# Performance work log

Hardware: AMD Instinct MI355X
Metric: run time of the kernel (lower is better)

The kernel has to match this reference:

```python
import math
import jax
import jax.numpy as jnp
from jax import lax

D_MODEL = 2048
BATCH = 2
SEQ = 4096
DEPTH = 4

GRID_W = 64
CTX_LEN = 256
N_MIXERS = 3
N_MOD = 9
NORM_EPS = 1e-6
ROPE_THETA = 10000.0
NEG_INF = -1e30
D_FF = 5504
A_HEAD_DIM = 128
A_HEADS = D_MODEL // A_HEAD_DIM
A_KV_HEADS = 4
A_GROUP = A_HEADS // A_KV_HEADS
A_Q_WIDTH = A_HEADS * A_HEAD_DIM
A_KV_WIDTH = A_KV_HEADS * A_HEAD_DIM
A_WINDOW = 128
A_BLOCK = 128
B_CHUNK = 128
B_WIDTH = 3 * D_MODEL
B_GROUPS = 8
B_GROUP_W = B_WIDTH // B_GROUPS
C_HEAD_DIM = 128
C_HEADS = D_MODEL // (2 * C_HEAD_DIM)
C_WIDTH = C_HEADS * 2 * C_HEAD_DIM
C_BLOCK = 128

N_A = len(range(0, DEPTH, N_MIXERS))
N_B = len(range(1, DEPTH, N_MIXERS))
N_C = len(range(2, DEPTH, N_MIXERS))


def rms_norm(x, g, eps=NORM_EPS):
    xf = x.astype(jnp.float32)
    y = xf * lax.rsqrt(jnp.mean(xf * xf, axis=-1, keepdims=True) + eps)
    return (y * g.astype(jnp.float32)).astype(x.dtype)


def layer_norm(x, g, b, eps=NORM_EPS):
    xf = x.astype(jnp.float32)
    mu = jnp.mean(xf, axis=-1, keepdims=True)
    xc = xf - mu
    y = xc * lax.rsqrt(jnp.mean(xc * xc, axis=-1, keepdims=True) + eps)
    return (y * g.astype(jnp.float32) + b.astype(jnp.float32)).astype(x.dtype)


def axial_rope(n_tokens, head_dim):
    rows = n_tokens // GRID_W
    row = jnp.repeat(jnp.arange(rows, dtype=jnp.float32), GRID_W)
    col = jnp.tile(jnp.arange(GRID_W, dtype=jnp.float32), rows)
    axis_dim = head_dim // 2
    inv = ROPE_THETA ** (-jnp.arange(0, axis_dim, 2, dtype=jnp.float32) / axis_dim)
    ang = jnp.concatenate([row[:, None] * inv, col[:, None] * inv], axis=-1)
    return jnp.cos(ang), jnp.sin(ang)


def apply_rope(x, cos, sin):
    xr = x.reshape(*x.shape[:-1], -1, 2)
    x0, x1 = xr[..., 0], xr[..., 1]
    c = cos[:, None, :].astype(x.dtype)
    s = sin[:, None, :].astype(x.dtype)
    return jnp.stack([x0 * c - x1 * s, x0 * s + x1 * c], axis=-1).reshape(x.shape)


def swiglu(h, w_in, w_out):
    g, u = jnp.split(h @ w_in, 2, axis=-1)
    return (jax.nn.silu(g) * u) @ w_out


def _pre(t, g, m, s):
    return rms_norm(t, g[2 * s]) * (1 + m[:, :, 3 * s + 1]) + m[:, :, 3 * s]


def _post(y, g, m, s):
    return m[:, :, 3 * s + 2] * rms_norm(y, g[2 * s + 1])


def _band(t):
    b, s = t.shape[:2]
    nb = s // A_BLOCK
    tp = jnp.pad(t, ((0, 0), (A_BLOCK, A_BLOCK), (0, 0), (0, 0)))
    tp = tp.reshape(b, nb + 2, A_BLOCK, *t.shape[2:])
    return jnp.concatenate([tp[:, :-2], tp[:, 1:-1], tp[:, 2:]], axis=2)


def window_gqa(h, hc, w_in, w_out, sink, cos, sin, need_ctx):
    b, s, _ = h.shape
    L = hc.shape[1]
    nb = s // A_BLOCK
    scale = A_HEAD_DIM ** -0.5

    def proj(t):
        T = t.shape[1]
        q, k, v = jnp.split(t @ w_in, [A_Q_WIDTH, A_Q_WIDTH + A_KV_WIDTH], axis=-1)
        return (q.reshape(b, T, A_HEADS, A_HEAD_DIM),
                k.reshape(b, T, A_KV_HEADS, A_HEAD_DIM),
                v.reshape(b, T, A_KV_HEADS, A_HEAD_DIM))

    q, k, v = proj(h)
    qc, kc, vc = proj(hc)
    q = apply_rope(q, cos, sin)
    k = apply_rope(k, cos, sin)
    qb = q.reshape(b, nb, A_BLOCK, A_KV_HEADS, A_GROUP, A_HEAD_DIM)
    kb, vb = _band(k), _band(v)
    qpos = jnp.arange(nb)[:, None, None] * A_BLOCK + jnp.arange(A_BLOCK)[None, :, None]
    kpos = (jnp.arange(nb)[:, None, None] - 1) * A_BLOCK + jnp.arange(3 * A_BLOCK)[None, None, :]
    valid = (jnp.abs(kpos - qpos) <= A_WINDOW) & (kpos >= 0) & (kpos < s)
    s_band = jnp.einsum('bnqkgd,bnmkd->bnkgqm', qb, kb).astype(jnp.float32) * scale
    s_band = jnp.where(valid[None, :, None, None], s_band, NEG_INF)
    s_ctx = jnp.einsum('bnqkgd,blkd->bnkgql', qb, kc).astype(jnp.float32) * scale
    sink_l = jnp.broadcast_to(sink.reshape(A_KV_HEADS, A_GROUP, 1, 1).astype(jnp.float32), s_ctx.shape[:-1] + (1,))
    p = jax.nn.softmax(jnp.concatenate([sink_l, s_ctx, s_band], axis=-1), axis=-1).astype(v.dtype)
    o = (jnp.einsum('bnkgql,blkd->bnqkgd', p[..., 1:1 + L], vc)
         + jnp.einsum('bnkgqm,bnmkd->bnqkgd', p[..., 1 + L:], vb))
    y = o.reshape(b, s, A_Q_WIDTH) @ w_out
    yc = None
    if need_ctx:
        qg = qc.reshape(b, L, A_KV_HEADS, A_GROUP, A_HEAD_DIM)
        sc = jnp.einsum('blkgd,bmkd->bkglm', qg, kc).astype(jnp.float32) * scale
        sink_c = jnp.broadcast_to(sink.reshape(A_KV_HEADS, A_GROUP, 1, 1).astype(jnp.float32), sc.shape[:-1] + (1,))
        pc = jax.nn.softmax(jnp.concatenate([sink_c, sc], axis=-1), axis=-1)[..., 1:].astype(vc.dtype)
        oc = jnp.einsum('bkglm,bmkd->blkgd', pc, vc)
        yc = oc.reshape(b, L, A_Q_WIDTH) @ w_out
    return y, yc


def chunk_mlp(t, w_in, vn_g, vn_b, w_s, b_s, w_out):
    b, T, _ = t.shape
    u, v = jnp.split(jax.nn.gelu(t @ w_in), 2, axis=-1)
    v = layer_norm(v, vn_g, vn_b)
    v = v.reshape(b, T // B_CHUNK, B_CHUNK, B_GROUPS, B_GROUP_W)
    v = jnp.einsum('gpq,bnqgc->bnpgc', w_s, v) + b_s.T[:, :, None]
    return (u * v.reshape(b, T, B_WIDTH)) @ w_out


def diff_attn(h, hc, w_in, w_out, lq1, lk1, lq2, lk2, subln_g, lam_init, cos, sin, need_ctx):
    b, s, _ = h.shape
    L = hc.shape[1]
    nb = s // C_BLOCK
    scale = C_HEAD_DIM ** -0.5
    lam = (jnp.exp(jnp.sum(lq1.astype(jnp.float32) * lk1.astype(jnp.float32)))
           - jnp.exp(jnp.sum(lq2.astype(jnp.float32) * lk2.astype(jnp.float32))) + lam_init)

    def proj(t):
        T = t.shape[1]
        q, k, v = jnp.split(t @ w_in, 3, axis=-1)
        return (q.reshape(b, T, C_HEADS, 2, C_HEAD_DIM),
                k.reshape(b, T, C_HEADS, 2, C_HEAD_DIM),
                v.reshape(b, T, C_HEADS, 2 * C_HEAD_DIM))

    def rope2(t):
        return apply_rope(t.reshape(b, s, 2 * C_HEADS, C_HEAD_DIM), cos, sin).reshape(t.shape)

    def finish(o):
        o = rms_norm(o, subln_g) * (1 - lam_init)
        return o.reshape(o.shape[0], o.shape[1], C_WIDTH) @ w_out

    q, k, v = proj(h)
    qc, kc, vc = proj(hc)
    q, k = rope2(q), rope2(k)
    qblocks = jnp.moveaxis(q.reshape(b, nb, C_BLOCK, C_HEADS, 2, C_HEAD_DIM), 1, 0)

    def block(qb):
        s_ctx = jnp.einsum('bqhcd,bkhcd->bhcqk', qb, kc).astype(jnp.float32) * scale
        s_lat = jnp.einsum('bqhcd,bkhcd->bhcqk', qb, k).astype(jnp.float32) * scale
        p = jax.nn.softmax(jnp.concatenate([s_ctx, s_lat], axis=-1), axis=-1)
        a = (p[:, :, 0] - lam * p[:, :, 1]).astype(v.dtype)
        return (jnp.einsum('bhqk,bkhe->bqhe', a[..., :L], vc)
                + jnp.einsum('bhqk,bkhe->bqhe', a[..., L:], v))

    o = lax.map(block, qblocks)
    o = jnp.moveaxis(o, 0, 1).reshape(b, s, C_HEADS, 2 * C_HEAD_DIM)
    y = finish(o)
    yc = None
    if need_ctx:
        sc = jnp.einsum('bqhcd,bkhcd->bhcqk', qc, kc).astype(jnp.float32) * scale
        pc = jax.nn.softmax(sc, axis=-1)
        ac = (pc[:, :, 0] - lam * pc[:, :, 1]).astype(vc.dtype)
        yc = finish(jnp.einsum('bhqk,bkhe->bqhe', ac, vc))
    return y, yc


def setup_inputs(seed: int = 0) -> dict:
    key = jax.random.key(seed)
    ks = jax.random.split(key, 32)
    D = D_MODEL

    def nrm(k, shape, s):
        return jax.random.normal(k, shape, jnp.float32) * s

    return {
        'x': nrm(ks[0], (BATCH, SEQ, D), 1.0),
        'c': nrm(ks[1], (BATCH, D), 1.0),
        'ctx': nrm(ks[2], (BATCH, CTX_LEN, D), 1.0),
        'c_ctx': nrm(ks[3], (D,), 1.0),
        'ada_w': nrm(ks[4], (DEPTH, D, N_MOD * D), 0.5 * D ** -0.5),
        'ada_b': nrm(ks[5], (DEPTH, N_MOD * D), 0.01),
        'norm_g': 1.0 + nrm(ks[6], (DEPTH, 6, D), 0.02),
        'ffn_w_in': nrm(ks[7], (DEPTH, 2, D, 2 * D_FF), D ** -0.5),
        'ffn_w_out': nrm(ks[8], (DEPTH, 2, D_FF, D), D_FF ** -0.5),
        'a_w_in': nrm(ks[9], (N_A, D, A_Q_WIDTH + 2 * A_KV_WIDTH), D ** -0.5),
        'a_w_out': nrm(ks[10], (N_A, A_Q_WIDTH, D), A_Q_WIDTH ** -0.5),
        'a_sink': nrm(ks[11], (N_A, A_HEADS), 1.0),
        'b_w_in': nrm(ks[12], (N_B, D, 2 * B_WIDTH), D ** -0.5),
        'b_vnorm_g': 1.0 + nrm(ks[13], (N_B, B_WIDTH), 0.02),
        'b_vnorm_b': nrm(ks[14], (N_B, B_WIDTH), 0.02),
        'b_ws': nrm(ks[15], (N_B, B_GROUPS, B_CHUNK, B_CHUNK), B_CHUNK ** -0.5),
        'b_bs': 1.0 + nrm(ks[16], (N_B, B_GROUPS, B_CHUNK), 0.1),
        'b_w_out': nrm(ks[17], (N_B, B_WIDTH, D), B_WIDTH ** -0.5),
        'c_w_in': nrm(ks[18], (N_C, D, 3 * C_WIDTH), D ** -0.5),
        'c_w_out': nrm(ks[19], (N_C, C_WIDTH, D), C_WIDTH ** -0.5),
        'c_lq1': nrm(ks[20], (N_C, C_HEAD_DIM), 0.1),
        'c_lk1': nrm(ks[21], (N_C, C_HEAD_DIM), 0.1),
        'c_lq2': nrm(ks[22], (N_C, C_HEAD_DIM), 0.1),
        'c_lk2': nrm(ks[23], (N_C, C_HEAD_DIM), 0.1),
        'c_subln_g': 1.0 + nrm(ks[24], (N_C, 2 * C_HEAD_DIM), 0.02),
    }


def reference(x, c, ctx, c_ctx, ada_w, ada_b, norm_g, ffn_w_in, ffn_w_out,
              a_w_in, a_w_out, a_sink,
              b_w_in, b_vnorm_g, b_vnorm_b, b_ws, b_bs, b_w_out,
              c_w_in, c_w_out, c_lq1, c_lk1, c_lq2, c_lk2, c_subln_g):
    b, s, d = x.shape
    cos, sin = axial_rope(s, A_HEAD_DIM)
    for i in range(DEPTH):
        kind, j = i % N_MIXERS, i // N_MIXERS
        ctx_live = i < DEPTH - 1
        ctx_read = ctx_live or kind != 1
        g = norm_g[i]
        m = (jax.nn.silu(c) @ ada_w[i] + ada_b[i]).reshape(b, 1, N_MOD, d)
        x = x + 0.5 * _post(swiglu(_pre(x, g, m, 0), ffn_w_in[i, 0], ffn_w_out[i, 0]), g, m, 0)
        hc = None
        if ctx_read:
            mc = (jax.nn.silu(c_ctx) @ ada_w[i] + ada_b[i]).reshape(1, 1, N_MOD, d)
            ctx = ctx + 0.5 * _post(swiglu(_pre(ctx, g, mc, 0), ffn_w_in[i, 0], ffn_w_out[i, 0]), g, mc, 0)
            hc = _pre(ctx, g, mc, 1)
        h = _pre(x, g, m, 1)
        if kind == 0:
            y, yc = window_gqa(h, hc, a_w_in[j], a_w_out[j], a_sink[j], cos, sin, ctx_live)
        elif kind == 1:
            y = chunk_mlp(h, b_w_in[j], b_vnorm_g[j], b_vnorm_b[j], b_ws[j], b_bs[j], b_w_out[j])
            yc = chunk_mlp(hc, b_w_in[j], b_vnorm_g[j], b_vnorm_b[j], b_ws[j], b_bs[j], b_w_out[j]) if ctx_live else None
        else:
            lam_init = 0.8 - 0.6 * math.exp(-0.3 * i)
            y, yc = diff_attn(h, hc, c_w_in[j], c_w_out[j], c_lq1[j], c_lk1[j], c_lq2[j], c_lk2[j],
                              c_subln_g[j], lam_init, cos, sin, ctx_live)
        x = x + _post(y, g, m, 1)
# ... rest of the reference not shown
```

## Files before the change

kernel.hip:

```cpp
#include <hip/hip_runtime.h>
#include <cstdio>
#include <cstdint>
#include <cmath>

#ifndef PROBE_ID
#define PROBE_ID 0
#endif
#ifndef MK_PER_PHASE
#define MK_PER_PHASE 0
#endif

namespace pg8 {
#define PG8_LAS __attribute__((address_space(3)))
typedef unsigned short bf16_t;
typedef short bf16x8 __attribute__((ext_vector_type(8)));
typedef float f32x4 __attribute__((ext_vector_type(4)));
typedef unsigned u32x4 __attribute__((ext_vector_type(4)));
__device__ __forceinline__ int opaque_tid() { int t = threadIdx.x; asm volatile("" : "+v"(t)); return t; }
constexpr int BM = 256, BK = 64, HALF = 128, HTB = HALF * BK * 2  , STAGE_BYTES = 8 * HTB, NXCD = 8, WGM = 8;

__host__ __device__ __forceinline__ int lds_byte(int r, int c) { const int st = (r >> 4) * 2 + (c >> 5), rr = r & 15, cc = c & 31, ob = rr * 64 + cc * 2; return st * 1024 + (ob ^ (((ob >> 9) & 1) << 5)); }
__host__ __device__ __forceinline__ void stage_rc(int b, int& R, int& C) { const int st = b / 1024, sb = b % 1024, swz = sb ^ (((sb >> 9) & 1) << 5); R = (st >> 1) * 16 + swz / 64; C = (st & 1) * 32 + (swz % 64) / 2; }
__host__ __device__ __forceinline__ int perm32(int rho) { const int n = rho >> 4, i = rho & 15; return 8 * (i >> 2) + 4 * n + (i & 3); }

// ... 446 lines not shown

struct XcdBarrier {
    unsigned* bar; unsigned x;
    volatile LAS unsigned* st;
};

__device__ __forceinline__ XcdBarrier xcd_barrier_post(unsigned* bar, volatile LAS unsigned* st) {
    XcdBarrier b; b.bar = bar; b.x = xb_xcc_id(); b.st = st;
    if (threadIdx.x == 0) (void)xb_add(&bar[XB_XCNT(b.x)], 1u);
    return b;
}
__device__ __forceinline__ void xcd_barrier_complete(unsigned* bar, unsigned x, unsigned& nloc, unsigned& nx) {
    const unsigned G = gridDim.x * gridDim.y * gridDim.z;
    unsigned sum, cnt, mine, sp = 0u;
    for (;;) {
        sum = 0u; cnt = 0u; mine = 0u;
#pragma unroll
        for (unsigned j = 0; j < 16; ++j) { const unsigned c = xb_ld(&bar[XB_XCNT(j)]); sum += c; cnt += (c > 0u) ? 1u : 0u; mine = (j == x) ? c : mine; }
        if (sum == G) break;
        __builtin_amdgcn_s_sleep(1);
        if ((++sp & 255u) == 0u) { if (xb_ld(&bar[XB_TMO])) break; if (sp > XB_SPIN_CAP) { atomicAdd(&bar[XB_TMO], 1u); break; } }
    }
    nloc = mine > 0u ? mine : 1u; nx = cnt > 0u ? cnt : 1u;
}

__device__ __forceinline__ void xcd_barrier(const XcdBarrier& b) {
    asm volatile("s_waitcnt vmcnt(0)" ::: "memory");
    __syncthreads();
    if (threadIdx.x == 0) {
        unsigned* bar = b.bar;
        __builtin_amdgcn_s_waitcnt(0);
        unsigned nloc = b.st[0], nx = b.st[1];
        if (nloc == 0u) { xcd_barrier_complete(bar, b.x, nloc, nx); b.st[0] = nloc; b.st[1] = nx; }
        const unsigned old = xb_add(&bar[XB_XSUB(b.x)], 1u);
        const unsigned gen = old / nloc;
        if (old + 1u == (gen + 1u) * nloc) {
            __builtin_amdgcn_fence(__ATOMIC_RELEASE, "agent");
            asm volatile("s_waitcnt vmcnt(0)" ::: "memory");
            const unsigned og = xb_add(&bar[XB_TOP], 1u);
            const unsigned tg = og / nx;
            if (og + 1u == (tg + 1u) * nx) xb_add(&bar[XB_TOPGEN], 1u);
            else XB_SPIN(xb_ld(&bar[XB_TOPGEN]) == tg, bar);
            __builtin_amdgcn_fence(__ATOMIC_ACQUIRE, "agent");
            xb_add(&bar[XB_XGEN(b.x)], 1u);
            asm volatile("s_waitcnt vmcnt(0)" ::: "memory");
        } else {
            XB_SPIN(xb_ld(&bar[XB_XGEN(b.x)]) == gen, bar);
            __builtin_amdgcn_fence(__ATOMIC_ACQUIRE, "agent");
            asm volatile("s_waitcnt vmcnt(0)" ::: "memory");
        }
    }
    __syncthreads();
}

__device__ __forceinline__ void transpose_item(const float* W, int K, int N, bf16* WT, int fc1map, LAS float* scr, int item, int lane) {
    const int nblk = N / 32, kb = item / nblk, nb = item % nblk, k0 = 64 * kb, n0 = 32 * nb;
    int rowbase = n0;
    if (fc1map) { rowbase = (n0 < DFF) ? 256 * (n0 / 128) + (n0 % 128) : 256 * ((n0 - DFF) / 128) + 128 + ((n0 - DFF) % 128); }
    float tv[32];
#pragma unroll
    for (int i = 0; i < 32; ++i) tv[i] = W[(size_t)(k0 + 2 * i + (lane >> 5)) * N + n0 + (lane & 31)];
#pragma unroll
    for (int i = 0; i < 32; ++i) scr[(2 * i + (lane >> 5)) * 33 + (lane & 31)] = tv[i];
    LDS_WAIT(); asm volatile("" ::: "memory");
    const int c = lane & 7;
#pragma unroll
    for (int j = 0; j < 4; ++j) { const int n = (lane >> 3) + 8 * j; const LAS float* s = scr + (8 * c) * 33 + n;
        v4u o; o.x = pk2(s[0 * 33], s[1 * 33]); o.y = pk2(s[2 * 33], s[3 * 33]); o.z = pk2(s[4 * 33], s[5 * 33]); o.w = pk2(s[6 * 33], s[7 * 33]);
        *(GAS v4u*)(WT + (size_t)(rowbase + n) * K + k0 + 8 * c) = o; }
    LDS_WAIT(); asm volatile("" ::: "memory");
}

struct KArgs { const float* in[25]; float* out; unsigned char* ws; int ph_lo, ph_hi, li; float lam_init; };

__device__ __forceinline__ float* modt(unsigned char* ws, int layer, int slot, int modrow, int which) { return (float*)(ws + WS_MODT) + ((size_t)(((layer * 3 + slot) * 3 + modrow) * 3 + which)) * DM; }

__device__ __forceinline__ void prologue_phase(const KArgs& args, LAS unsigned char* L, int bx, int G) {
    const int tid = pg8::opaque_tid(), lane = tid & 63, wave = __builtin_amdgcn_readfirstlane(tid >> 6);
    unsigned char* ws = args.ws;
    LAS float* sl = (LAS float*)L;
    for (int i = tid; i < 3 * DM; i += NWAVES * 64) { const int r = i / DM, k = i % DM; const float v = (r < 2) ? args.in[1][r * DM + k] : args.in[3][k]; sl[i] = v / (1.0f + expf(-v)); }
    __syncthreads();
    LAS float* part = (LAS float*)(L + 24576);
    for (int item = bx; item < NLAYER * 72; item += G) {
        const int layer = item / 72, n0 = (item % 72) * 256;
        const float* W = args.in[4] + ((size_t)layer * DM + wave * 256) * NMODC + n0 + lane * 4;
        const LAS float* s0 = sl + wave * 256;
        f32x4 a0 = {0.f, 0.f, 0.f, 0.f}, a1 = a0, a2 = a0;
#pragma unroll 8
        for (int kk = 0; kk < 256; ++kk) { const f32x4 w = *(const f32x4*)(W + (size_t)kk * NMODC); a0 += w * s0[kk]; a1 += w * s0[DM + kk]; a2 += w * s0[2 * DM + kk]; }
        *(LAS f32x4*)(part + (wave * 3 + 0) * 256 + lane * 4) = a0; *(LAS f32x4*)(part + (wave * 3 + 1) * 256 + lane * 4) = a1; *(LAS f32x4*)(part + (wave * 3 + 2) * 256 + lane * 4) = a2;
        __syncthreads();
        for (int idx = tid; idx < 768; idx += NWAVES * 64) { const int r = idx >> 8, cc = idx & 255, n = n0 + cc; float m = args.in[5][layer * NMODC + n];
#pragma unroll
            for (int w = 0; w < 8; ++w) m += part[(w * 3 + r) * 256 + cc];
            const int k9 = n / DM, c = n % DM, s = k9 / 3, which = k9 % 3; const float* g = args.in[6] + (size_t)layer * 6 * DM;
            if (which == 0) modt(ws, layer, s, r, 2)[c] = m;
            else if (which == 1) modt(ws, layer, s, r, 1)[c] = g[(2 * s) * DM + c] * (1.0f + m);
            else modt(ws, layer, s, r, 0)[c] = (s == 1 ? 1.0f : 0.5f) * m * g[(2 * s + 1) * DM + c]; }
        __syncthreads();
    }
    {
        LAS float* scr = (LAS float*)(L + 49152 + wave * 8448);
        const int gw = bx * NWAVES + wave, NGW = G * NWAVES;
        constexpr int I_FC1 = (DM / 64) * (NFC1 / 32), I_FC2 = (DFF / 64) * (DM / 32), I_AIN = (DM / 64) * (A_N / 32), I_SQ = (DM / 64) * (DM / 32), I_BIN = (DM / 64) * (B_N / 32), I_BOUT = (B_W / 64) * (DM / 32), I_CIN = (DM / 64) * (C_N / 32);
        constexpr int NITEMS = 8 * I_FC1 + 8 * I_FC2 + 2 * I_AIN + 2 * I_SQ + I_BIN + I_BOUT + I_CIN + I_SQ;
        for (int it = gw; it < NITEMS; it += NGW) {
            int r = it;
            if (r < 8 * I_FC1) { const int mat = r / I_FC1; transpose_item(args.in[7] + (size_t)mat * DM * NFC1, DM, NFC1, (bf16*)(ws + WS_WFC1) + (size_t)mat * NFC1 * DM, 1, scr, r % I_FC1, lane); continue; } r -= 8 * I_FC1;
            if (r < 8 * I_FC2) { const int mat = r / I_FC2; transpose_item(args.in[8] + (size_t)mat * DFF * DM, DFF, DM, (bf16*)(ws + WS_WFC2) + (size_t)mat * DM * DFF, 0, scr, r % I_FC2, lane); continue; } r -= 8 * I_FC2;
            if (r < 2 * I_AIN) { const int mat = r / I_AIN; transpose_item(args.in[9] + (size_t)mat * DM * A_N, DM, A_N, (bf16*)(ws + WS_WAIN) + (size_t)mat * A_N * DM, 0, scr, r % I_AIN, lane); continue; } r -= 2 * I_AIN;
            if (r < 2 * I_SQ) { const int mat = r / I_SQ; transpose_item(args.in[10] + (size_t)mat * DM * DM, DM, DM, (bf16*)(ws + WS_WAOUT) + (size_t)mat * DM * DM, 0, scr, r % I_SQ, lane); continue; } r -= 2 * I_SQ;
            if (r < I_BIN) { transpose_item(args.in[12], DM, B_N, (bf16*)(ws + WS_WBIN), 0, scr, r, lane); continue; } r -= I_BIN;
            if (r < I_BOUT) { transpose_item(args.in[17], B_W, DM, (bf16*)(ws + WS_WBOUT), 0, scr, r, lane); continue; } r -= I_BOUT;
            if (r < I_CIN) { transpose_item(args.in[18], DM, C_N, (bf16*)(ws + WS_WCIN), 0, scr, r, lane); continue; } r -= I_CIN;
            transpose_item(args.in[19], DM, DM, (bf16*)(ws + WS_WCOUT), 0, scr, r, lane);
        }
    }
    for (int e = bx * NWAVES * 64 + tid; e < SEQ * 64; e += G * NWAVES * 64) { const int t = e >> 6, p = e & 63, pi = p & 31;
        const float inv = (float)pow(10000.0, -(double)pi / 32.0); const float ang = (float)((p < 32) ? (t >> 6) : (t & 63)) * inv;
        float* o = (float*)(ws + WS_ROPE) + (size_t)e * 2; o[0] = (float)cos((double)ang); o[1] = (float)sin((double)ang); }
    for (int e = bx * NWAVES * 64 + tid; e < 8 * 128 * 128; e += G * NWAVES * 64) ((bf16*)(ws + WS_BSW))[e] = (bf16)f2bf(args.in[15][e]);
    if (bx == 0) { float* sm = (float*)(ws + WS_SMALL);
        for (int e = tid; e < SM_END; e += NWAVES * 64) { float v = 0.f;
            if (e < SM_VNG) { if (e < 32) v = args.in[11][e]; }
            else if (e < SM_VNB) v = args.in[13][e - SM_VNG];
            else if (e < SM_BS) v = args.in[14][e - SM_VNB];
            else if (e < SM_LQ1) v = args.in[16][e - SM_BS];
            else if (e < SM_LK1) v = args.in[20][e - SM_LQ1];
            else if (e < SM_LQ2) v = args.in[21][e - SM_LK1];
            else if (e < SM_LK2) v = args.in[22][e - SM_LQ2];
            else if (e < SM_SUBG) v = args.in[23][e - SM_LK2];
            else v = args.in[24][e - SM_SUBG];
            sm[e] = v; } }
}

__device__ __forceinline__ void norm_phase(const float* xs_lat, const float* xs_ctx, float* xd_lat, float* xd_ctx, const bf16* Y, const float* postT, const float* preT, bf16* H, int nrows) {
    const int tid = pg8::opaque_tid(), lane = tid & 63, gw = blockIdx.x * NWAVES + __builtin_amdgcn_readfirstlane(tid >> 6), NGW = gridDim.x * NWAVES;
    for (int row = gw; row < nrows; row += NGW) {
        const int modrow = row < SEQ ? 0 : (row < MLAT ? 1 : 2);
        const float* xs = (row < MLAT) ? xs_lat + (size_t)row * DM : xs_ctx + (size_t)(row - MLAT) * DM;
        float* xd = (row < MLAT) ? xd_lat + (size_t)row * DM : xd_ctx + (size_t)(row - MLAT) * DM;
        f32x4 xv[8];
#pragma unroll
        for (int j = 0; j < 8; ++j) xv[j] = *(const f32x4*)(xs + 256 * j + 4 * lane);
        if (Y) {
            const bf16* yr = Y + (size_t)row * DM; const float* At = postT + (size_t)modrow * 3 * DM;
            f32x4 yv[8]; float ss = 0.f;
#pragma unroll
            for (int j = 0; j < 8; ++j) { const v2u raw = *(const v2u*)(yr + 256 * j + 4 * lane);
                yv[j].x = __builtin_bit_cast(float, raw.x << 16); yv[j].y = __builtin_bit_cast(float, raw.x & 0xffff0000u); yv[j].z = __builtin_bit_cast(float, raw.y << 16); yv[j].w = __builtin_bit_cast(float, raw.y & 0xffff0000u);
                ss += (yv[j].x * yv[j].x + yv[j].y * yv[j].y) + (yv[j].z * yv[j].z + yv[j].w * yv[j].w); }
            const float ry = 1.0f / sqrtf(wave_sum(ss) * (1.0f / DM) + EPS);
#pragma unroll
            for (int j = 0; j < 8; ++j) { const f32x4 a = *(const f32x4*)(At + 256 * j + 4 * lane); xv[j] += yv[j] * ry * a; }
        }
#pragma unroll
        for (int j = 0; j < 8; ++j) *(f32x4*)(xd + 256 * j + 4 * lane) = xv[j];
        if (H) {
            const float* Bt = preT + (size_t)(modrow * 3 + 1) * DM; const float* Ct = preT + (size_t)(modrow * 3 + 2) * DM;
            float ss = 0.f;
#pragma unroll
            for (int j = 0; j < 8; ++j) ss += (xv[j].x * xv[j].x + xv[j].y * xv[j].y) + (xv[j].z * xv[j].z + xv[j].w * xv[j].w);
            const float rx = 1.0f / sqrtf(wave_sum(ss) * (1.0f / DM) + EPS);
            bf16* hr = H + (size_t)row * DM;
#pragma unroll
            for (int j = 0; j < 8; ++j) { const f32x4 b = *(const f32x4*)(Bt + 256 * j + 4 * lane), c = *(const f32x4*)(Ct + 256 * j + 4 * lane); const f32x4 h = xv[j] * rx * b + c;
                v2u o; o.x = pk2(h.x, h.y); o.y = pk2(h.z, h.w); *(v2u*)(hr + 256 * j + 4 * lane) = o; }
        }
    }
}
__device__ __forceinline__ void vstats_phase(const bf16* QKV, float* stats, int nrows) {
    const int tid = pg8::opaque_tid(), lane = tid & 63, gw = blockIdx.x * NWAVES + __builtin_amdgcn_readfirstlane(tid >> 6), NGW = gridDim.x * NWAVES;
    for (int row = gw; row < nrows; row += NGW) {
        const bf16* vr = QKV + (size_t)row * B_N + B_W + lane * 8; bf16x8 raw[12]; float s = 0.f;
#pragma unroll
        for (int i = 0; i < 12; ++i) { raw[i] = *(const bf16x8*)(vr + i * 512);
#pragma unroll
            for (int e = 0; e < 8; ++e) s += bf2f((unsigned short)raw[i][e]); }
        const float mean = wave_sum(s) * (1.0f / B_W); float q = 0.f;
#pragma unroll
        for (int i = 0; i < 12; ++i)
#pragma unroll
            for (int e = 0; e < 8; ++e) { const float d = bf2f((unsigned short)raw[i][e]) - mean; q += d * d; }
        const float rstd = 1.0f / sqrtf(wave_sum(q) * (1.0f / B_W) + EPS);
        if (lane == 0) { stats[2 * row] = mean; stats[2 * row + 1] = rstd; }
    }
}
__device__ __forceinline__ void spatial_phase(bf16* QKV, const bf16* BSW, const float* stats, const float* vg, const float* vb, const float* bs, LAS unsigned char* L, int nchunks, int bx, int G) {
    const int tid = pg8::opaque_tid(), lane = tid & 63, wave = __builtin_amdgcn_readfirstlane(tid >> 6);
    constexpr int PITCH = 136;
    LAS bf16* T = (LAS bf16*)L;
    const int hi = lane >> 5, r32 = lane & 31;
    for (int u = bx; u < nchunks * 24; u += G) {
        const int third = u % 3, g = (u / 3) % 8, ch = u / 24, row0 = ch * 128, cbase = g * 768 + third * 256;
        { const int q = tid & 127, c8b = tid >> 7; const float mu = stats[2 * (row0 + q)], rs = stats[2 * (row0 + q) + 1];
          const bf16* vr = QKV + (size_t)(row0 + q) * B_N + B_W + cbase;
#pragma unroll
          for (int i = 0; i < 8; ++i) { const int c0 = (4 * i + c8b) * 8; const bf16x8 raw = *(const bf16x8*)(vr + c0);
              const f32x4 g0 = *(const f32x4*)(vg + cbase + c0), g1 = *(const f32x4*)(vg + cbase + c0 + 4), b0 = *(const f32x4*)(vb + cbase + c0), b1 = *(const f32x4*)(vb + cbase + c0 + 4);
#pragma unroll
              for (int e = 0; e < 8; ++e) { const float gm = e < 4 ? g0[e & 3] : g1[e & 3], bt = e < 4 ? b0[e & 3] : b1[e & 3];
                  T[(c0 + e) * PITCH + q] = (bf16)f2bf((bf2f((unsigned short)raw[e]) - mu) * rs * gm + bt); } } }
        __syncthreads();
        f32x16 acc[4] = {};
        const bf16* Wg = BSW + (size_t)g * 16384 + (size_t)r32 * 128 + hi * 8;
#pragma unroll
        for (int ks = 0; ks < 8; ++ks) { const bf16x8 bfr = *(const LAS bf16x8*)(T + (32 * wave + r32) * PITCH + ks * 16 + hi * 8);
#pragma unroll
            for (int mb = 0; mb < 4; ++mb) { const bf16x8 afr = *(const bf16x8*)(Wg + mb * 32 * 128 + ks * 16); acc[mb] = __builtin_amdgcn_mfma_f32_32x32x16_bf16(afr, bfr, acc[mb], 0, 0, 0); } }
        const int col = cbase + 32 * wave + r32;
#pragma unroll
        for (int mb = 0; mb < 4; ++mb)
#pragma unroll
            for (int r = 0; r < 16; ++r) { const int p = mb * 32 + (r & 3) + 8 * (r >> 2) + 4 * hi; bf16* up = QKV + (size_t)(row0 + p) * B_N + col;
                *up = (bf16)f2bf(bf2f(*up) * (acc[mb][r] + bs[g * 128 + p])); }
        __syncthreads();
    }
}
__device__ __forceinline__ void combine_phase(const float* OC, bf16* AO, const float* lq1, const float* lk1, const float* lq2, const float* lk2, const float* sg, float lam_init, int nrows) {
    const int tid = pg8::opaque_tid(), lane = tid & 63, gw = blockIdx.x * NWAVES + __builtin_amdgcn_readfirstlane(tid >> 6), NGW = gridDim.x * NWAVES;
    const float d1 = wave_sum(lq1[lane] * lk1[lane] + lq1[lane + 64] * lk1[lane + 64]), d2 = wave_sum(lq2[lane] * lk2[lane] + lq2[lane + 64] * lk2[lane + 64]);
    const float lam = expf(d1) - expf(d2) + lam_init;
    const f32x4 gv = *(const f32x4*)(sg + 4 * lane) * (1.0f - lam_init);
    for (int row = gw; row < nrows; row += NGW) {
        const float* orow = OC + (size_t)row * 4096; bf16* ar = AO + (size_t)row * DM;
#pragma unroll
        for (int h = 0; h < 8; ++h) { const f32x4 a = *(const f32x4*)(orow + (2 * h) * 256 + 4 * lane), b = *(const f32x4*)(orow + (2 * h + 1) * 256 + 4 * lane); const f32x4 o = a - lam * b;
            const float rs = 1.0f / sqrtf(wave_sum((o.x * o.x + o.y * o.y) + (o.z * o.z + o.w * o.w)) * (1.0f / 256.0f) + EPS); const f32x4 v = o * rs * gv;
            v2u w; w.x = pk2(v.x, v.y); w.y = pk2(v.z, v.w); *(v2u*)(ar + h * 256 + 4 * lane) = w; }
    }
}

template <int K, int LDA>
__device__ __forceinline__ void ctx_tile(const bf16* A, const bf16* Bt, bf16* Yc, int tile, LAS unsigned char* L) {
    const int tid = pg8::opaque_tid(), lane = tid & 63, wave = __builtin_amdgcn_readfirstlane(tid >> 6), r32 = lane & 31, hi = lane >> 5;
    const int row0 = (tile >> 5) * 64, col0 = (tile & 31) * 64;
    constexpr int NB = K / 64;
    static_assert(K % 64 == 0, "K must be a multiple of 64");
    LAS unsigned char* W = L + wave * 16384;
    const int lr = lane >> 3, lc = lane & 7;
    const bf16* ag = A + (size_t)(row0 + lr) * LDA + lc * 8;
    const bf16* bg = Bt + (size_t)(col0 + lr) * K + lc * 8;
    const int wofs = lr * 128 + ((lc ^ (lr & 7)) << 4);
    const int rofs = r32 * 128;
    f32x16 acc00 = {}, acc01 = {}, acc10 = {}, acc11 = {};
    bf16x8 ga[8], gb[8];
    int kb = wave;
    if (kb < NB) {
#pragma unroll
        for (int i = 0; i < 8; ++i) { ga[i] = *(const bf16x8*)(ag + (size_t)(8 * i) * LDA + kb * 64); gb[i] = *(const bf16x8*)(bg + (size_t)(8 * i) * K + kb * 64); }
    }
    for (; kb < NB; kb += 8) {
#pragma unroll
        for (int i = 0; i < 8; ++i) { *(LAS bf16x8*)(W + i * 1024 + wofs) = ga[i]; *(LAS bf16x8*)(W + 8192 + i * 1024 + wofs) = gb[i]; }
        if (kb + 8 < NB) {
#pragma unroll
            for (int i = 0; i < 8; ++i) { ga[i] = *(const bf16x8*)(ag + (size_t)(8 * i) * LDA + (kb + 8) * 64); gb[i] = *(const bf16x8*)(bg + (size_t)(8 * i) * K + (kb + 8) * 64); }
        }
#pragma unroll
        for (int s = 0; s < 4; ++s) { const int ch = (((2 * s + hi) ^ (r32 & 7)) << 4);
            const bf16x8 a0 = *(const LAS bf16x8*)(W + rofs + ch), a1 = *(const LAS bf16x8*)(W + 4096 + rofs + ch), b0 = *(const LAS bf16x8*)(W + 8192 + rofs + ch), b1 = *(const LAS bf16x8*)(W + 12288 + rofs + ch);
            acc00 = __builtin_amdgcn_mfma_f32_32x32x16_bf16(a0, b0, acc00, 0, 0, 0); acc01 = __builtin_amdgcn_mfma_f32_32x32x16_bf16(a0, b1, acc01, 0, 0, 0);
            acc10 = __builtin_amdgcn_mfma_f32_32x32x16_bf16(a1, b0, acc10, 0, 0, 0); acc11 = __builtin_amdgcn_mfma_f32_32x32x16_bf16(a1, b1, acc11, 0, 0, 0); }
    }
    LDS_WAIT(); asm volatile("" ::: "memory");
    LAS float* red = (LAS float*)L + wave * 4096;
#pragma unroll
    for (int r = 0; r < 16; ++r) { const int m = (r & 3) + 8 * (r >> 2) + 4 * hi;
        red[m * 64 + r32] = acc00[r]; red[m * 64 + 32 + r32] = acc01[r]; red[(32 + m) * 64 + r32] = acc10[r]; red[(32 + m) * 64 + 32 + r32] = acc11[r]; }
    __syncthreads();
    { const int o = tid * 8, m = o >> 6, n = o & 63; f32x4 s0 = {0.f, 0.f, 0.f, 0.f}, s1 = s0;
#pragma unroll
      for (int w = 0; w < 8; ++w) { s0 += *(const LAS f32x4*)((LAS float*)L + w * 4096 + o); s1 += *(const LAS f32x4*)((LAS float*)L + w * 4096 + o + 4); }
      v4u w4; w4.x = pk2(s0.x, s0.y); w4.y = pk2(s0.z, s0.w); w4.z = pk2(s1.x, s1.y); w4.w = pk2(s1.z, s1.w);
      *(v4u*)(Yc + (size_t)(row0 + m) * DM + col0 + n) = w4; }
    __syncthreads();
}

__global__ void __launch_bounds__(NWAVES * 64, 2) fwd(KArgs args) {
    extern __shared__ __attribute__((aligned(16))) unsigned char lds[];
    LAS unsigned char* L = (LAS unsigned char*)lds;
    const int tid = threadIdx.x, G = gridDim.x, bx = blockIdx.x;
    unsigned char* ws0 = args.ws;
    for (int u = tid; u < (LDS_BYTES - RING_BYTES) / 4; u += NWAVES * 64) ((LAS unsigned*)(L + RING_BYTES))[u] = 0u;
    __syncthreads();
    const int lo = args.ph_lo, hi = args.ph_hi;
    XcdBarrier bar; bar.bar = (unsigned*)(ws0 + WS_CTL) + CW_BAR + args.li * XCD_BAR_WORDS; bar.x = 0; bar.st = (volatile LAS unsigned*)(L + MISC_OFF + 32);
    if (hi - lo > 1) bar = xcd_barrier_post((unsigned*)(ws0 + WS_CTL) + CW_BAR + args.li * XCD_BAR_WORDS, (volatile LAS unsigned*)(L + MISC_OFF + 32));
    int ph = 0;
#define PHASE_BEGIN if (ph >= lo && ph < hi) {
#define PHASE_END   if (ph + 1 < hi) xcd_barrier(bar); } ++ph;
#define SETUP_PTRS() unsigned char* ws = args.ws; asm volatile("" : "+s"(ws)); float* XL = args.out; asm volatile("" : "+s"(XL)); float* XC = (float*)(ws + WS_XC); \
    bf16* H = (bf16*)(ws + WS_H); bf16* HID = (bf16*)(ws + WS_HID); bf16* Y = (bf16*)(ws + WS_Y); bf16* QKV = (bf16*)(ws + WS_QKV); bf16* AO = (bf16*)(ws + WS_AO); float* OC = (float*)(ws + WS_OC); \
    const float* ROPE = (const float*)(ws + WS_ROPE); const float* SM = (const float*)(ws + WS_SMALL); (void)XC; (void)HID; (void)Y; (void)QKV; (void)AO; (void)OC; (void)ROPE; (void)SM; (void)H

    { SETUP_PTRS();
    PHASE_BEGIN
#ifndef OFF_PRO
    for (int rep_ = 0; rep_ < (PROBE_ID == 1 ? 2 : 1); ++rep_) { prologue_phase(args, L, bx, G); }
#endif
    PHASE_END
    PHASE_BEGIN norm_phase(args.in[0], args.in[2], XL, XC, nullptr, nullptr, modt(ws, 0, 0, 0, 0), H, MALL); PHASE_END }

    for (int sl = 0; sl < 3 * NLAYER; ++sl) {
        SETUP_PTRS();
        const int layer = sl / 3, typ = sl % 3, kind = layer % 3, jm = layer / 3; const bool lastl = (layer == NLAYER - 1);
        const int Mrows = (lastl && typ >= 1) ? MLAT : MALL;
        pg8::Gemm gy;
        if (typ != 1) {
            const int f = (typ == 0) ? 0 : 1;
            PHASE_BEGIN
                pg8::Gemm g{H, (const bf16*)(ws + WS_WFC1) + (size_t)(layer * 2 + f) * NFC1 * DM, Mrows, NFC1, DM, DM}; pg8::StaticOrder S; S.init(Mrows, NFC1, G, bx);
                pg8::EpiSwiglu E{HID, DFF};
                #ifndef OFF_FC1
                for (int rep_ = 0; rep_ < (PROBE_ID == 2 ? 2 : 1); ++rep_) { pg8::gemm_phase<pg8::EpiSwiglu, pg8::StaticOrder, true, true, DM, DM>(L, g, S, E); }
#endif
            PHASE_END
            gy = pg8::Gemm{HID, (const bf16*)(ws + WS_WFC2) + (size_t)(layer * 2 + f) * DM * DFF, Mrows, DM, DFF, DFF};
        } else {
            if (kind != 1) {
                PHASE_BEGIN
                    const int N = (kind == 0) ? A_N : C_N;
                    pg8::Gemm g{H, (kind == 0) ? (const bf16*)(ws + WS_WAIN) + (size_t)jm * A_N * DM : (const bf16*)(ws + WS_WCIN), MALL, N, DM, DM}; pg8::StaticOrder S; S.init(MALL, N, G, bx);
                    pg8::EpiBf16X<0> E{QKV, N, ROPE, (kind == 0) ? 2560 : 4096};
                    #ifndef OFF_ROPE
                    for (int rep_ = 0; rep_ < (PROBE_ID == 8 ? 2 : 1); ++rep_) { pg8::gemm_phase<pg8::EpiBf16X<0>, pg8::StaticOrder, true, true, DM, DM>(L, g, S, E); }
#endif
                PHASE_END
            } else {
                PHASE_BEGIN
                    pg8::Gemm g{H, (const bf16*)(ws + WS_WBIN), MALL, B_N, DM, DM}; pg8::StaticOrder S; S.init(MALL, B_N, G, bx);
                    pg8::EpiBf16X<1> E{QKV, B_N, nullptr, 0};
                    #ifndef OFF_GELU
                    for (int rep_ = 0; rep_ < (PROBE_ID == 9 ? 2 : 1); ++rep_) { pg8::gemm_phase<pg8::EpiBf16X<1>, pg8::StaticOrder, true, true, DM, DM>(L, g, S, E); }
#endif
                PHASE_END
            }
            if (kind == 0) {
                PHASE_BEGIN
                    const int nlat = NBATCH * 16 * 16, nall = nlat + (lastl ? 0 : NBATCH * 16);
                    for (int u = bx; u < nall; u += G) {
                        att::Args a; a.qkv = QKV; a.ld = A_N; a.n0 = 4; a.has_sink = 1; a.out = AO; a.ldo = DM;
                        if (u < nlat) { const int qb = u & 15, h = (u >> 4) & 15, b = u >> 8;
                            a.qrow0 = b * SEQ + qb * 256; a.qcol = h * 128; a.kcol = 2048 + (h >> 2) * 128; a.vcol = 2560 + (h >> 2) * 128; a.ctxrow0 = MLAT + b * CTXL; a.latrow0 = b * SEQ;
                            a.kstart = qb * 256 - 128; a.n1 = 8; a.qpos0 = qb * 256; a.sink = SM[SM_SINK + jm * 16 + h]; a.ocol = h * 128; }
                        else { const int cu = u - nlat, h = cu & 15, b = cu >> 4;
                            a.qrow0 = MLAT + b * CTXL; a.qcol = h * 128; a.kcol = 2048 + (h >> 2) * 128; a.vcol = 2560 + (h >> 2) * 128; a.ctxrow0 = MLAT + b * CTXL; a.latrow0 = b * SEQ;
                            a.kstart = 0; a.n1 = 0; a.qpos0 = 0; a.sink = SM[SM_SINK + jm * 16 + h]; a.ocol = h * 128; }
                        #ifndef OFF_ATTA
                        for (int rep_ = 0; rep_ < (PROBE_ID == 7 ? 2 : 1); ++rep_) { att::attn_unit<true, true, A_N>(a, (char*)lds); }
#endif
                    }
                PHASE_END
                gy = pg8::Gemm{AO, (const bf16*)(ws + WS_WAOUT) + (size_t)jm * DM * DM, Mrows, DM, DM, DM};
            } else if (kind == 1) {
                PHASE_BEGIN vstats_phase(QKV, (float*)(ws + WS_STATS), MALL); PHASE_END
                PHASE_BEGIN
#ifndef OFF_SPA
                spatial_phase(QKV, (const bf16*)(ws + WS_BSW), (const float*)(ws + WS_STATS), SM + SM_VNG, SM + SM_VNB, SM + SM_BS, L, MALL / 128, bx, G);
#endif
                PHASE_END
                gy = pg8::Gemm{QKV, (const bf16*)(ws + WS_WBOUT), Mrows, DM, B_W, B_N};
            } else {
                PHASE_BEGIN
                    const int nlat = NBATCH * 32 * 16, nall = nlat + (lastl ? 0 : NBATCH * 32);
                    for (int u = bx; u < nall; u += G) {
                        att::Args a; a.qkv = QKV; a.ld = C_N; a.n0 = 4; a.has_sink = 0; a.sink = 0.f; a.out = OC; a.ldo = 4096; a.kstart = 0; a.qpos0 = 0;
                        int b, combo;
                        if (u < nlat) { const int qb = u & 15; combo = (u >> 4) & 31; b = u >> 9; a.qrow0 = b * SEQ + qb * 256; a.n1 = 64; }
                        else { const int cu = u - nlat; combo = cu & 31; b = cu >> 5; a.qrow0 = MLAT + b * CTXL; a.n1 = 0; }
                        const int hc = combo >> 1, vh = combo & 1;
                        a.qcol = hc * 128; a.kcol = 2048 + hc * 128; a.vcol = 4096 + (hc >> 1) * 256 + vh * 128; a.ctxrow0 = MLAT + b * CTXL; a.latrow0 = b * SEQ; a.ocol = hc * 256 + vh * 128;
                        #ifndef OFF_ATTC
                        for (int rep_ = 0; rep_ < (PROBE_ID == 6 ? 2 : 1); ++rep_) { att::attn_unit<false, false, C_N>(a, (char*)lds); }
#endif
                    }
                PHASE_END
                PHASE_BEGIN combine_phase(OC, AO, SM + SM_LQ1, SM + SM_LK1, SM + SM_LQ2, SM + SM_LK2, SM + SM_SUBG, args.lam_init, MALL); PHASE_END
                gy = pg8::Gemm{AO, (const bf16*)(ws + WS_WCOUT), Mrows, DM, DM, DM};
            }
        }
        PHASE_BEGIN
            const bool hasctx = (gy.M == MALL); gy.M = MLAT;
            pg8::StaticOrder S; S.init(MLAT, DM, G, bx); pg8::EpiBf16X<2> E{Y, DM, nullptr, 0};
            bf16* Yc = Y + (size_t)MLAT * DM;
            if (typ != 1) { for (int rep_ = 0; rep_ < (PROBE_ID == 3 ? 2 : 1); ++rep_) { pg8::gemm_phase<pg8::EpiBf16X<2>, pg8::StaticOrder, true, true, DFF, DFF>(L, gy, S, E); }
                for (int rep_ = 0; rep_ < (PROBE_ID == 4 ? 2 : 1); ++rep_) { if (hasctx) for (int t = bx; t < 256; t += G) ctx_tile<DFF, DFF>(gy.A + (size_t)MLAT * DFF, gy.Bt, Yc, t, L); } }
            else if (kind == 1) { pg8::gemm_phase<pg8::EpiBf16X<2>, pg8::StaticOrder, true, true, B_W, B_N>(L, gy, S, E);
                if (hasctx) for (int t = bx; t < 256; t += G) ctx_tile<B_W, B_N>(gy.A + (size_t)MLAT * B_N, gy.Bt, Yc, t, L); }
            else { pg8::gemm_phase<pg8::EpiBf16X<2>, pg8::StaticOrder, true, true, DM, DM>(L, gy, S, E);
                if (hasctx) for (int t = bx; t < 256; t += G) ctx_tile<DM, DM>(gy.A + (size_t)MLAT * DM, gy.Bt, Yc, t, L); }
        PHASE_END
        PHASE_BEGIN
            const bool fin = (sl == 3 * NLAYER - 1);
            const int nl = (typ == 2) ? layer + 1 : layer, ns = (typ == 2) ? 0 : typ + 1;
            if (PROBE_ID == 5) norm_phase(XL, XC, (float*)(ws + WS_END), (float*)(ws + WS_END + 64 * MiB), Y, modt(ws, layer, typ, 0, 0), fin ? nullptr : modt(ws, nl, ns, 0, 0), fin ? nullptr : (bf16*)(ws + WS_END + 72 * MiB), Mrows);
            norm_phase(XL, XC, XL, XC, Y, modt(ws, layer, typ, 0, 0), fin ? nullptr : modt(ws, nl, ns, 0, 0), fin ? nullptr : H, Mrows);
        PHASE_END
    }
#undef PHASE_BEGIN
#undef PHASE_END
}

static int count_phases() { int n = 2; for (int sl = 0; sl < 3 * NLAYER; ++sl) { const int layer = sl / 3, typ = sl % 3, kind = layer % 3; n += (typ != 1) ? 3 : (kind == 0 ? 4 : 5); } return n; }
extern "C" void kernel_launch(void* const* d_in, const int* in_sizes, int n_in, void* d_out, int out_size, void* d_ws, size_t ws_size, hipStream_t stream) {
    static int grid = 0;
    if (grid == 0) {
        if (n_in != 25 || in_sizes[0] != MLAT * DM || out_size != MLAT * DM || ws_size < WS_END) { fprintf(stderr, "kernel_launch: unexpected shapes (n_in %d, in0 %d, out %d, ws %zu < %zu)\n", n_in, n_in > 0 ? in_sizes[0] : -1, out_size, ws_size, (size_t)WS_END); grid = -1; return; }
        int dev = 0, cus = 0, per_cu = 0;
        if (hipGetDevice(&dev) != hipSuccess || hipDeviceGetAttribute(&cus, hipDeviceAttributeMultiprocessorCount, dev) != hipSuccess) { grid = -1; return; }
        if (hipFuncSetAttribute((const void*)fwd, hipFuncAttributeMaxDynamicSharedMemorySize, LDS_BYTES) != hipSuccess) { fprintf(stderr, "kernel_launch: hipFuncSetAttribute failed\n"); grid = -1; return; }
        if (hipOccupancyMaxActiveBlocksPerMultiprocessor(&per_cu, (const void*)fwd, NWAVES * 64, LDS_BYTES) != hipSuccess || per_cu < 1) fprintf(stderr, "kernel_launch: occupancy query reports %d\n", per_cu);
        (void)hipGetLastError();
        grid = cus;
    }
    if (grid < 0) return;
    if (hipMemsetAsync((char*)d_ws + WS_CTL, 0, CTL_BYTES, stream) != hipSuccess) return;
    KArgs a{};
    for (int i = 0; i < 25; ++i) a.in[i] = (const float*)d_in[i];
    a.out = (float*)d_out; a.ws = (unsigned char*)d_ws; a.lam_init = (float)(0.8 - 0.6 * exp(-0.3 * 2.0));
    const int nph = count_phases();
#if MK_PER_PHASE
    for (int p = 0; p < nph; ++p) { a.ph_lo = p; a.ph_hi = p + 1; a.li = 0; hipLaunchKernelGGL(fwd, dim3(grid), dim3(NWAVES * 64), LDS_BYTES, stream, a); }
#else
    a.ph_lo = 0; a.ph_hi = nph; a.li = 0; hipLaunchKernelGGL(fwd, dim3(grid), dim3(NWAVES * 64), LDS_BYTES, stream, a);
#endif
    const hipError_t le = hipPeekAtLastError();
    if (le != hipSuccess) fprintf(stderr, "kernel_launch: launch failed: %s\n", hipGetErrorName(le));
}
```

Measured before the change: 7.425 ms.

## Restructure gMLP spatial gating to reuse attention PV path and compact output buffer

Rewrites the chunked gMLP spatial gating phase. Each unit now covers a 128-column slice, and work units go from 24 to 48 per chunk. The normalised V half is staged in LDS using the attention V layout, and the position mixing runs through the attention PV MFMA helper. The gated result is written to a separate contiguous buffer of width B_W instead of a strided in-place read-modify-write of QKV, so the output GEMM reads a dense A matrix with lda = B_W. It also adds probe repetition loops in the prologue and global address-space casts on the workspace pointers; the in-place scalar bf16 updates it replaces were uncoalesced.

```diff
diff --git a/kernel.hip b/kernel.hip
--- a/kernel.hip
+++ b/kernel.hip
@@ -552,6 +552,7 @@
     for (int i = tid; i < 3 * DM; i += NWAVES * 64) { const int r = i / DM, k = i % DM; const float v = (r < 2) ? args.in[1][r * DM + k] : args.in[3][k]; sl[i] = v / (1.0f + expf(-v)); }
     __syncthreads();
     LAS float* part = (LAS float*)(L + 24576);
+    for (int rep_ = 0; rep_ < (PROBE_ID == 11 ? 2 : 1); ++rep_)
     for (int item = bx; item < NLAYER * 72; item += G) {
         const int layer = item / 72, n0 = (item % 72) * 256;
         const float* W = args.in[4] + ((size_t)layer * DM + wave * 256) * NMODC + n0 + lane * 4;
@@ -575,6 +576,7 @@
         const int gw = bx * NWAVES + wave, NGW = G * NWAVES;
         constexpr int I_FC1 = (DM / 64) * (NFC1 / 32), I_FC2 = (DFF / 64) * (DM / 32), I_AIN = (DM / 64) * (A_N / 32), I_SQ = (DM / 64) * (DM / 32), I_BIN = (DM / 64) * (B_N / 32), I_BOUT = (B_W / 64) * (DM / 32), I_CIN = (DM / 64) * (C_N / 32);
         constexpr int NITEMS = 8 * I_FC1 + 8 * I_FC2 + 2 * I_AIN + 2 * I_SQ + I_BIN + I_BOUT + I_CIN + I_SQ;
+        for (int rep_ = 0; rep_ < (PROBE_ID == 12 ? 2 : 1); ++rep_)
         for (int it = gw; it < NITEMS; it += NGW) {
             int r = it;
             if (r < 8 * I_FC1) { const int mat = r / I_FC1; transpose_item(args.in[7] + (size_t)mat * DM * NFC1, DM, NFC1, (bf16*)(ws + WS_WFC1) + (size_t)mat * NFC1 * DM, 1, scr, r % I_FC1, lane); continue; } r -= 8 * I_FC1;
@@ -587,6 +589,7 @@
             transpose_item(args.in[19], DM, DM, (bf16*)(ws + WS_WCOUT), 0, scr, r, lane);
         }
     }
+    for (int rep_ = 0; rep_ < (PROBE_ID == 13 ? 2 : 1); ++rep_)
     for (int e = bx * NWAVES * 64 + tid; e < SEQ * 64; e += G * NWAVES * 64) { const int t = e >> 6, p = e & 63, pi = p & 31;
         const float inv = (float)pow(10000.0, -(double)pi / 32.0); const float ang = (float)((p < 32) ? (t >> 6) : (t & 63)) * inv;
         float* o = (float*)(ws + WS_ROPE) + (size_t)e * 2; o[0] = (float)cos((double)ang); o[1] = (float)sin((double)ang); }
@@ -657,34 +660,46 @@
         if (lane == 0) { stats[2 * row] = mean; stats[2 * row + 1] = rstd; }
     }
 }
-__device__ __forceinline__ void spatial_phase(bf16* QKV, const bf16* BSW, const float* stats, const float* vg, const float* vb, const float* bs, LAS unsigned char* L, int nchunks, int bx, int G) {
-    const int tid = pg8::opaque_tid(), lane = tid & 63, wave = __builtin_amdgcn_readfirstlane(tid >> 6);
-    constexpr int PITCH = 136;
-    LAS bf16* T = (LAS bf16*)L;
-    const int hi = lane >> 5, r32 = lane & 31;
-    for (int u = bx; u < nchunks * 24; u += G) {
-        const int third = u % 3, g = (u / 3) % 8, ch = u / 24, row0 = ch * 128, cbase = g * 768 + third * 256;
-        { const int q = tid & 127, c8b = tid >> 7; const float mu = stats[2 * (row0 + q)], rs = stats[2 * (row0 + q) + 1];
-          const bf16* vr = QKV + (size_t)(row0 + q) * B_N + B_W + cbase;
-#pragma unroll
-          for (int i = 0; i < 8; ++i) { const int c0 = (4 * i + c8b) * 8; const bf16x8 raw = *(const bf16x8*)(vr + c0);
-              const f32x4 g0 = *(const f32x4*)(vg + cbase + c0), g1 = *(const f32x4*)(vg + cbase + c0 + 4), b0 = *(const f32x4*)(vb + cbase + c0), b1 = *(const f32x4*)(vb + cbase + c0 + 4);
-#pragma unroll
-              for (int e = 0; e < 8; ++e) { const float gm = e < 4 ? g0[e & 3] : g1[e & 3], bt = e < 4 ? b0[e & 3] : b1[e & 3];
-                  T[(c0 + e) * PITCH + q] = (bf16)f2bf((bf2f((unsigned short)raw[e]) - mu) * rs * gm + bt); } } }
+__device__ __forceinline__ void spatial_phase(const bf16* QKV, bf16* Gout, const bf16* BSW, const float* stats, const float* vg, const float* vb, const float* bs, char* lds, int nchunks, int bx, int G) {
+    const int tid = pg8::opaque_tid(), lane = tid & 63, wave = __builtin_amdgcn_readfirstlane(tid >> 6), r32 = lane & 31, hi = lane >> 5;
+    constexpr int OP = 132;
+    float* Ob = (float*)(lds + 32768);
+    const int sr = tid >> 4, sc = (tid & 15) * 8, pb = wave & 3, dh = wave >> 2;
+    for (int u = bx; u < nchunks * 48; u += G) {
+        const int cb = u % 6, g = (u / 6) & 7, ch = u / 48, row0 = ch * 128, c0 = g * 768 + cb * 128;
+        bf16x8 ureg[4];
+#pragma unroll
+        for (int i = 0; i < 4; ++i) ureg[i] = *(const bf16x8*)(QKV + (size_t)(row0 + sr + 32 * i) * B_N + c0 + sc);
+        { const f32x4 g0 = *(const f32x4*)(vg + c0 + sc), g1 = *(const f32x4*)(vg + c0 + sc + 4), b0 = *(const f32x4*)(vb + c0 + sc), b1 = *(const f32x4*)(vb + c0 + sc + 4);
+#pragma unroll
+          for (int i = 0; i < 4; ++i) { const int q = sr + 32 * i; const bf16x8 raw = *(const bf16x8*)(QKV + (size_t)(row0 + q) * B_N + B_W + c0 + sc);
+              const float mu = stats[2 * (row0 + q)], rs = stats[2 * (row0 + q) + 1]; float t[8];
+#pragma unroll
+              for (int e = 0; e < 8; ++e) t[e] = (bf2f((unsigned short)raw[e]) - mu) * rs * (e < 4 ? g0[e & 3] : g1[e & 3]) + (e < 4 ? b0[e & 3] : b1[e & 3]);
+              v4u w; w.x = pk2(t[0], t[1]); w.y = pk2(t[2], t[3]); w.z = pk2(t[4], t[5]); w.w = pk2(t[6], t[7]);
+              *(v4u*)(lds + (i >> 1) * 16384 + att::v_st(sr + 32 * (i & 1), sc)) = w; } }
         __syncthreads();
-        f32x16 acc[4] = {};
-        const bf16* Wg = BSW + (size_t)g * 16384 + (size_t)r32 * 128 + hi * 8;
-#pragma unroll
-        for (int ks = 0; ks < 8; ++ks) { const bf16x8 bfr = *(const LAS bf16x8*)(T + (32 * wave + r32) * PITCH + ks * 16 + hi * 8);
-#pragma unroll
-            for (int mb = 0; mb < 4; ++mb) { const bf16x8 afr = *(const bf16x8*)(Wg + mb * 32 * 128 + ks * 16); acc[mb] = __builtin_amdgcn_mfma_f32_32x32x16_bf16(afr, bfr, acc[mb], 0, 0, 0); } }
-        const int col = cbase + 32 * wave + r32;
-#pragma unroll
-        for (int mb = 0; mb < 4; ++mb)
-#pragma unroll
-            for (int r = 0; r < 16; ++r) { const int p = mb * 32 + (r & 3) + 8 * (r >> 2) + 4 * hi; bf16* up = QKV + (size_t)(row0 + p) * B_N + col;
-                *up = (bf16)f2bf(bf2f(*up) * (acc[mb][r] + bs[g * 128 + p])); }
+        bf16x8 pa[2][4];
+        { const bf16* Wg = BSW + (size_t)g * 16384 + (size_t)(pb * 32 + r32) * 128 + hi * 8;
+#pragma unroll
+          for (int kt = 0; kt < 2; ++kt)
+#pragma unroll
+              for (int kk = 0; kk < 4; ++kk) pa[kt][kk] = *(const bf16x8*)(Wg + kt * 64 + kk * 16); }
+        f32x16 o0 = {}, o1 = {};
+#pragma unroll
+        for (int kt = 0; kt < 2; ++kt) { const int vbase = (int)(uintptr_t)(lds + kt * 16384) + att::v_rd_base(lane);
+            if (dh == 0) { att::pv_one<0>(o0, vbase, pa[kt][0], pa[kt][1], pa[kt][2], pa[kt][3]); att::pv_one<1>(o1, vbase, pa[kt][0], pa[kt][1], pa[kt][2], pa[kt][3]); }
+            else { att::pv_one<2>(o0, vbase, pa[kt][0], pa[kt][1], pa[kt][2], pa[kt][3]); att::pv_one<3>(o1, vbase, pa[kt][0], pa[kt][1], pa[kt][2], pa[kt][3]); } }
+#pragma unroll
+        for (int r = 0; r < 16; ++r) { const int p = pb * 32 + (r & 3) + 8 * (r >> 2) + 4 * hi; Ob[p * OP + dh * 64 + r32] = o0[r]; Ob[p * OP + dh * 64 + 32 + r32] = o1[r]; }
+        __syncthreads();
+#pragma unroll
+        for (int i = 0; i < 4; ++i) { const int p = sr + 32 * i; const float bias = bs[g * 128 + p];
+            const f32x4 x0 = *(const f32x4*)(Ob + p * OP + sc), x1 = *(const f32x4*)(Ob + p * OP + sc + 4); float t[8];
+#pragma unroll
+            for (int e = 0; e < 8; ++e) t[e] = bf2f((unsigned short)ureg[i][e]) * ((e < 4 ? x0[e & 3] : x1[e & 3]) + bias);
+            v4u w; w.x = pk2(t[0], t[1]); w.y = pk2(t[2], t[3]); w.z = pk2(t[4], t[5]); w.w = pk2(t[6], t[7]);
+            *(v4u*)(Gout + (size_t)(row0 + p) * B_W + c0 + sc) = w; }
         __syncthreads();
     }
 }
@@ -761,14 +776,15 @@
     int ph = 0;
 #define PHASE_BEGIN if (ph >= lo && ph < hi) {
 #define PHASE_END   if (ph + 1 < hi) xcd_barrier(bar); } ++ph;
-#define SETUP_PTRS() unsigned char* ws = args.ws; asm volatile("" : "+s"(ws)); float* XL = args.out; asm volatile("" : "+s"(XL)); float* XC = (float*)(ws + WS_XC); \
+#define SETUP_PTRS() GAS unsigned char* wsg_ = (GAS unsigned char*)args.ws; asm volatile("" : "+s"(wsg_)); unsigned char* ws = (unsigned char*)wsg_; \
+    GAS float* xlg_ = (GAS float*)args.out; asm volatile("" : "+s"(xlg_)); float* XL = (float*)xlg_; float* XC = (float*)(ws + WS_XC); \
     bf16* H = (bf16*)(ws + WS_H); bf16* HID = (bf16*)(ws + WS_HID); bf16* Y = (bf16*)(ws + WS_Y); bf16* QKV = (bf16*)(ws + WS_QKV); bf16* AO = (bf16*)(ws + WS_AO); float* OC = (float*)(ws + WS_OC); \
     const float* ROPE = (const float*)(ws + WS_ROPE); const float* SM = (const float*)(ws + WS_SMALL); (void)XC; (void)HID; (void)Y; (void)QKV; (void)AO; (void)OC; (void)ROPE; (void)SM; (void)H
 
     { SETUP_PTRS();
     PHASE_BEGIN
 #ifndef OFF_PRO
-    for (int rep_ = 0; rep_ < (PROBE_ID == 1 ? 2 : 1); ++rep_) { prologue_phase(args, L, bx, G); }
+    prologue_phase(args, L, bx, G);
 #endif
     PHASE_END
     PHASE_BEGIN norm_phase(args.in[0], args.in[2], XL, XC, nullptr, nullptr, modt(ws, 0, 0, 0, 0), H, MALL); PHASE_END }
@@ -827,11 +843,9 @@
             } else if (kind == 1) {
                 PHASE_BEGIN vstats_phase(QKV, (float*)(ws + WS_STATS), MALL); PHASE_END
                 PHASE_BEGIN
-#ifndef OFF_SPA
-                spatial_phase(QKV, (const bf16*)(ws + WS_BSW), (const float*)(ws + WS_STATS), SM + SM_VNG, SM + SM_VNB, SM + SM_BS, L, MALL / 128, bx, G);
-#endif
+spatial_phase(QKV, (bf16*)OC, (const bf16*)(ws + WS_BSW), (const float*)(ws + WS_STATS), SM + SM_VNG, SM + SM_VNB, SM + SM_BS, (char*)lds, MALL / 128, bx, G);
                 PHASE_END
-                gy = pg8::Gemm{QKV, (const bf16*)(ws + WS_WBOUT), Mrows, DM, B_W, B_N};
+                gy = pg8::Gemm{(const bf16*)OC, (const bf16*)(ws + WS_WBOUT), Mrows, DM, B_W, B_W};
             } else {
                 PHASE_BEGIN
                     const int nlat = NBATCH * 32 * 16, nall = nlat + (lastl ? 0 : NBATCH * 32);
@@ -857,8 +871,8 @@
             bf16* Yc = Y + (size_t)MLAT * DM;
             if (typ != 1) { for (int rep_ = 0; rep_ < (PROBE_ID == 3 ? 2 : 1); ++rep_) { pg8::gemm_phase<pg8::EpiBf16X<2>, pg8::StaticOrder, true, true, DFF, DFF>(L, gy, S, E); }
                 for (int rep_ = 0; rep_ < (PROBE_ID == 4 ? 2 : 1); ++rep_) { if (hasctx) for (int t = bx; t < 256; t += G) ctx_tile<DFF, DFF>(gy.A + (size_t)MLAT * DFF, gy.Bt, Yc, t, L); } }
-            else if (kind == 1) { pg8::gemm_phase<pg8::EpiBf16X<2>, pg8::StaticOrder, true, true, B_W, B_N>(L, gy, S, E);
-                if (hasctx) for (int t = bx; t < 256; t += G) ctx_tile<B_W, B_N>(gy.A + (size_t)MLAT * B_N, gy.Bt, Yc, t, L); }
+            else if (kind == 1) { pg8::gemm_phase<pg8::EpiBf16X<2>, pg8::StaticOrder, true, true, B_W, B_W>(L, gy, S, E);
+                if (hasctx) for (int t = bx; t < 256; t += G) ctx_tile<B_W, B_W>(gy.A + (size_t)MLAT * B_W, gy.Bt, Yc, t, L); }
             else { pg8::gemm_phase<pg8::EpiBf16X<2>, pg8::StaticOrder, true, true, DM, DM>(L, gy, S, E);
                 if (hasctx) for (int t = bx; t < 256; t += G) ctx_tile<DM, DM>(gy.A + (size_t)MLAT * DM, gy.Bt, Yc, t, L); }
         PHASE_END
```

Result: no change. 7.294 ms (-1.8%).
